# Performance work log

Measured on AMD Instinct MI355X. Metric: run time of the kernel, lower is better.

The kernel has to match this reference:

```python
import math
import jax, jax.numpy as jnp
from jax import lax
import numpy as np

D_MODEL = 2048
BATCH = 8
SEQ = 2048
DEPTH = 4

HEAD_DIM = 64
N_MIXERS = 4
GROUP_WIDTH = D_MODEL // N_MIXERS
N_HEADS = GROUP_WIDTH // HEAD_DIM
NSA_KV_HEADS = 2
NSA_GQA = N_HEADS // NSA_KV_HEADS
CMP_LEN = 32
CMP_STRIDE = 16
SLC_LEN = 64
SLC_TOP = 16
WINDOW = 512
FORCE_BONUS = 1.0e3
N_BUCKETS = 32
MAX_DISTANCE = 1024
CONV_W = 3
CHUNK = 128
Q_BLOCK = 128
D_FF = -(-8 * D_MODEL // (3 * 256)) * 256
NEG_INF = -1.0e30

A_Q_COLS = N_HEADS * HEAD_DIM
A_KV_COLS = 6 * NSA_KV_HEADS * HEAD_DIM
A_GATE_COLS = 3 * N_HEADS
B_COLS = 3 * GROUP_WIDTH
C_COLS = 2 * GROUP_WIDTH
D_COLS = 3 * GROUP_WIDTH
SPLIT_POINTS = (A_Q_COLS, A_Q_COLS + A_KV_COLS, A_Q_COLS + A_KV_COLS + A_GATE_COLS, A_Q_COLS + A_KV_COLS + A_GATE_COLS + B_COLS, A_Q_COLS + A_KV_COLS + A_GATE_COLS + B_COLS + C_COLS)
W_IN_COLS = SPLIT_POINTS[-1] + D_COLS


def rms_norm(x, g, eps=1e-6):
    xf = x.astype(jnp.float32)
    y = xf * lax.rsqrt(jnp.mean(xf * xf, axis=-1, keepdims=True) + eps)
    return (y * g.astype(jnp.float32)).astype(x.dtype)


def layer_norm_noaffine(x, eps=1e-5):
    xf = x.astype(jnp.float32)
    mu = jnp.mean(xf, axis=-1, keepdims=True)
    var = jnp.mean(jnp.square(xf - mu), axis=-1, keepdims=True)
    return ((xf - mu) * lax.rsqrt(var + eps)).astype(x.dtype)


def gelu(x):
    return jax.nn.gelu(x, approximate=True)


def rel_bucket(dist):
    n = jnp.maximum(dist, 0)
    max_exact = N_BUCKETS // 2
    nf = jnp.maximum(n, 1).astype(jnp.float32)
    large = max_exact + (jnp.log(nf / max_exact) / math.log(MAX_DISTANCE / max_exact) * (N_BUCKETS - max_exact)).astype(jnp.int32)
    large = jnp.minimum(large, N_BUCKETS - 1)
    return jnp.where(n < max_exact, n, large)


def rel_bias_heads(dist, table):
    b = table[rel_bucket(dist)].astype(jnp.float32)
    b = jnp.moveaxis(b, -1, 0)
    return b.reshape(NSA_KV_HEADS, NSA_GQA, *dist.shape)


def masked_softmax(s, mask):
    s = jnp.where(mask, s, NEG_INF)
    p = jax.nn.softmax(s, axis=-1)
    return jnp.where(mask, p, 0.0)


def cmp_slc_overlap(n_cmp, n_slc):
    c0 = np.arange(n_cmp)[:, None] * CMP_STRIDE
    s0 = np.arange(n_slc)[None, :] * SLC_LEN
    ov = np.minimum(c0 + CMP_LEN, s0 + SLC_LEN) - np.maximum(c0, s0)
    return (np.maximum(ov, 0) / CMP_LEN).astype(np.float32)


def nsa_attention(q, k_c, v_c, k_s, v_s, k_w, v_w, gates, q_gain, k_gain, cmp_pos, cmp_w1, cmp_w2, rel_table):
    B, T = q.shape[0], q.shape[1]
    G, R, Dh = NSA_KV_HEADS, NSA_GQA, HEAD_DIM
    scale = Dh ** -0.5
    q = rms_norm(q, q_gain).reshape(B, T, G, R, Dh)
    k_s = rms_norm(k_s, k_gain)
    k_w = rms_norm(k_w, k_gain)
    t_pos = jnp.arange(T, dtype=jnp.int32)

    n_cmp = (T - CMP_LEN) // CMP_STRIDE + 1
    blk = np.arange(n_cmp)[:, None] * CMP_STRIDE + np.arange(CMP_LEN)[None, :]

    def compress(z, i):
        zb = z[:, blk] + cmp_pos[i][None, None, :, None, :]
        zb = zb.transpose(0, 1, 3, 2, 4).reshape(B, n_cmp, G, CMP_LEN * Dh)
        return gelu(zb @ cmp_w1[i]) @ cmp_w2[i]

    kc = rms_norm(compress(k_c, 0), k_gain)
    vc = compress(v_c, 1)
    cmp_end = jnp.asarray(blk[:, -1], jnp.int32)
    dist_c = t_pos[:, None] - cmp_end[None, :]
    s_c = jnp.einsum('btgrd,bngd->bgrtn', q, kc).astype(jnp.float32) * scale + rel_bias_heads(dist_c, rel_table)
    p_c = masked_softmax(s_c, dist_c >= 0)
    o_cmp = jnp.einsum('bgrtn,bngd->btgrd', p_c.astype(vc.dtype), vc)

    n_slc = T // SLC_LEN
    top = min(SLC_TOP, n_slc)
    imp = jnp.einsum('bgrtn,nj->bgtj', p_c, jnp.asarray(cmp_slc_overlap(n_cmp, n_slc)))
    j_idx = jnp.arange(n_slc, dtype=jnp.int32)
    cur = t_pos // SLC_LEN
    valid = (j_idx[None, :] * SLC_LEN) <= t_pos[:, None]
    forced = (j_idx[None, :] == 0) | (j_idx[None, :] == cur[:, None]) | (j_idx[None, :] == cur[:, None] - 1)
    score = jnp.where(valid, imp + jnp.where(forced, FORCE_BONUS, 0.0), NEG_INF)
    _, sel = lax.top_k(score, top)

    ks_blk = k_s.reshape(B, n_slc, SLC_LEN, G, Dh).transpose(0, 3, 1, 2, 4)
    vs_blk = v_s.reshape(B, n_slc, SLC_LEN, G, Dh).transpose(0, 3, 1, 2, 4)
    pad = ((0, 0), (WINDOW, 0), (0, 0), (0, 0))
    kw_pad = jnp.pad(k_w, pad)
    vw_pad = jnp.pad(v_w, pad)
    table_g = rel_table.reshape(N_BUCKETS, G, R)
    g_idx = jnp.arange(G)[None, :, None, None, None]
    gather_blocks = jax.vmap(jax.vmap(lambda blocks, ix: blocks[ix]))
    win_len = WINDOW + Q_BLOCK

    def block_fn(qb):
        qs = qb * Q_BLOCK
        qt = qs + jnp.arange(Q_BLOCK, dtype=jnp.int32)
        qblk = lax.dynamic_slice_in_dim(q, qs, Q_BLOCK, axis=1)
        ix = lax.dynamic_slice_in_dim(sel, qs, Q_BLOCK, axis=2)
        ksel = gather_blocks(ks_blk, ix)
        vsel = gather_blocks(vs_blk, ix)
        kpos = ix[..., None] * SLC_LEN + jnp.arange(SLC_LEN, dtype=jnp.int32)
        d_s = qt[None, None, :, None, None] - kpos
        b_s = jnp.moveaxis(table_g[rel_bucket(d_s), g_idx].astype(jnp.float32), -1, 2)
        s_s = jnp.einsum('btgrd,bgtkld->bgrtkl', qblk, ksel).astype(jnp.float32) * scale + b_s
        shp = s_s.shape
        p_s = masked_softmax(s_s.reshape(B, G, R, Q_BLOCK, -1), (d_s >= 0).reshape(B, G, 1, Q_BLOCK, -1)).reshape(shp)
        o_s = jnp.einsum('bgrtkl,bgtkld->btgrd', p_s.astype(vsel.dtype), vsel)
        kw = lax.dynamic_slice_in_dim(kw_pad, qs, win_len, axis=1)
        vw = lax.dynamic_slice_in_dim(vw_pad, qs, win_len, axis=1)
        kp = qs - WINDOW + jnp.arange(win_len, dtype=jnp.int32)
        d_w = qt[:, None] - kp[None, :]
        m_w = (d_w >= 0) & (d_w < WINDOW) & (kp[None, :] >= 0)
        s_w = jnp.einsum('btgrd,bsgd->bgrts', qblk, kw).astype(jnp.float32) * scale + rel_bias_heads(d_w, rel_table)
        p_w = masked_softmax(s_w, m_w)
        o_w = jnp.einsum('bgrts,bsgd->btgrd', p_w.astype(vw.dtype), vw)
        return o_s, o_w

    o_slc, o_win = lax.map(block_fn, jnp.arange(T // Q_BLOCK, dtype=jnp.int32))
    o_slc = jnp.moveaxis(o_slc, 0, 1).reshape(B, T, G, R, Dh)
    o_win = jnp.moveaxis(o_win, 0, 1).reshape(B, T, G, R, Dh)

    g = jax.nn.sigmoid(gates.astype(jnp.float32)).astype(q.dtype).reshape(B, T, G, R, 3)
    o = g[..., 0:1] * o_cmp + g[..., 1:2] * o_slc + g[..., 2:3] * o_win
    return o.reshape(B, T, G * R * Dh)


def short_conv_mixer(cols, conv_w):
    b_gate, c_gate, h = jnp.split(cols, 3, axis=-1)
    z = c_gate * h
    T = z.shape[1]
    zp = jnp.pad(z, ((0, 0), (CONV_W - 1, 0), (0, 0)))
    y = conv_w[0] * zp[:, 0:T]
    for i in range(1, CONV_W):
        y = y + conv_w[i] * zp[:, i:i + T]
    return b_gate * y


def spatial_gating_mixer(cols, sgu_w, sgu_b):
    B, T = cols.shape[0], cols.shape[1]
    u, v = jnp.split(gelu(cols), 2, axis=-1)
    v = layer_norm_noaffine(v).reshape(B, T // CHUNK, CHUNK, N_HEADS, HEAD_DIM)
    w = sgu_w * jnp.asarray(np.tril(np.ones((CHUNK, CHUNK), np.float32)), sgu_w.dtype)
    s = jnp.einsum('hpq,bcqhe->bcphe', w, v) + sgu_b.T[None, None, :, :, None]
    return u * s.reshape(B, T, GROUP_WIDTH)


def stick_breaking_attention(q, k, v):
    B, T, H, Dh = q.shape
    scale = Dh ** -0.5
    outs = []
    for qb in range(T // Q_BLOCK):
        qs, qe = qb * Q_BLOCK, (qb + 1) * Q_BLOCK
        z = jnp.einsum('bthd,bshd->bhts', q[:, qs:qe], k[:, :qe]).astype(jnp.float32) * scale
        mask = jnp.asarray(np.arange(qe)[None, :] < np.arange(qs, qe)[:, None])
        log_beta = jax.nn.log_sigmoid(z)
        log_1m = jnp.where(mask, log_beta - z, 0.0)
        tail = lax.cumsum(log_1m, axis=3, reverse=True) - log_1m
        a = jnp.where(mask, jnp.exp(log_beta + tail), 0.0)
        outs.append(jnp.einsum('bhts,bshd->bthd', a.astype(v.dtype), v[:, :qe]))
    return jnp.concatenate(outs, axis=1).reshape(B, T, H * Dh)


def setup_inputs(seed: int = 0) -> dict:
    key = jax.random.key(seed)
    ks = jax.random.split(key, 18)
    f32 = jnp.float32

    def nrm(k, shape, scale):
        return jax.random.normal(k, shape, f32) * scale

    res_scale = (2 * DEPTH) ** -0.5
    return {
        'x': nrm(ks[0], (BATCH, SEQ, D_MODEL), 1.0),
        'w_in': nrm(ks[1], (DEPTH, D_MODEL, W_IN_COLS), D_MODEL ** -0.5),
        'w_out': nrm(ks[2], (DEPTH, D_MODEL, D_MODEL), D_MODEL ** -0.5 * res_scale),
        'norm_mix': 1.0 + nrm(ks[3], (DEPTH, D_MODEL), 0.05),
        'norm_ffn': 1.0 + nrm(ks[4], (DEPTH, D_MODEL), 0.05),
        'q_gain': 1.0 + nrm(ks[5], (DEPTH, HEAD_DIM), 0.05),
        'k_gain': 1.0 + nrm(ks[6], (DEPTH, HEAD_DIM), 0.05),
        'cmp_pos': nrm(ks[7], (DEPTH, 2, CMP_LEN, HEAD_DIM), 0.1),
        'cmp_w1': nrm(ks[8], (DEPTH, 2, CMP_LEN * HEAD_DIM, HEAD_DIM), (CMP_LEN * HEAD_DIM) ** -0.5),
        'cmp_w2': nrm(ks[9], (DEPTH, 2, HEAD_DIM, HEAD_DIM), HEAD_DIM ** -0.5),
        'rel_table': nrm(ks[10], (N_BUCKETS, N_HEADS), 0.5),
        'conv_w': nrm(ks[11], (DEPTH, CONV_W, GROUP_WIDTH), CONV_W ** -0.5),
        'sgu_w': nrm(ks[12], (DEPTH, N_HEADS, CHUNK, CHUNK), CHUNK ** -0.5),
        'sgu_b': 1.0 + nrm(ks[13], (DEPTH, N_HEADS, CHUNK), 0.1),
        'group_gain': 1.0 + nrm(ks[14], (DEPTH, D_MODEL), 0.05),
        'w_ffn_gate': nrm(ks[15], (DEPTH, D_MODEL, D_FF), D_MODEL ** -0.5),
        'w_ffn_up': nrm(ks[16], (DEPTH, D_MODEL, D_FF), D_MODEL ** -0.5),
        'w_ffn_down': nrm(ks[17], (DEPTH, D_FF, D_MODEL), D_FF ** -0.5 * res_scale),
    }


def reference(x, w_in, w_out, norm_mix, norm_ffn, q_gain, k_gain, cmp_pos, cmp_w1, cmp_w2, rel_table, conv_w, sgu_w, sgu_b, group_gain, w_ffn_gate, w_ffn_up, w_ffn_down):
    B, T = x.shape[0], x.shape[1]
    for l in range(DEPTH):
        h = rms_norm(x, norm_mix[l])
        proj = h @ w_in[l]
        a_q, a_kv, a_g, b_cols, c_cols, d_cols = jnp.split(proj, SPLIT_POINTS, axis=-1)
        kv = a_kv.reshape(B, T, 6, NSA_KV_HEADS, HEAD_DIM)
        o_a = nsa_attention(a_q.reshape(B, T, N_HEADS, HEAD_DIM), kv[:, :, 0], kv[:, :, 1], kv[:, :, 2], kv[:, :, 3], kv[:, :, 4], kv[:, :, 5], a_g.reshape(B, T, N_HEADS, 3), q_gain[l], k_gain[l], cmp_pos[l], cmp_w1[l], cmp_w2[l], rel_table)
        o_b = short_conv_mixer(b_cols, conv_w[l])
        o_c = spatial_gating_mixer(c_cols, sgu_w[l], sgu_b[l])
# ... rest of the reference not shown
```

## Files before the change

kernel.hip:

```cpp
#include <hip/hip_runtime.h>
#include <hip/hip_cooperative_groups.h>
#include <cstdio>
#include <cstdint>
namespace cg = cooperative_groups;
__device__ __forceinline__ int otid() { int t = threadIdx.x; asm volatile("" : "+v"(t)); return t; }
namespace pg8 {
#define PG8_LAS __attribute__((address_space(3)))
typedef unsigned short bf16_t;
typedef short bf16x8 __attribute__((ext_vector_type(8)));
typedef float f32x4 __attribute__((ext_vector_type(4)));
typedef unsigned u32x4 __attribute__((ext_vector_type(4)));
constexpr int BM = 256, BK = 64, HALF = 128, HTB = HALF * BK * 2  , STAGE_BYTES = 8 * HTB, NXCD = 8, WGM = 8;

__host__ __device__ __forceinline__ int lds_byte(int r, int c) { const int st = (r >> 4) * 2 + (c >> 5), rr = r & 15, cc = c & 31, ob = rr * 64 + cc * 2; return st * 1024 + (ob ^ (((ob >> 9) & 1) << 5)); }
__host__ __device__ __forceinline__ void stage_rc(int b, int& R, int& C) { const int st = b / 1024, sb = b % 1024, swz = sb ^ (((sb >> 9) & 1) << 5); R = (st >> 1) * 16 + swz / 64; C = (st & 1) * 32 + (swz % 64) / 2; }
__host__ __device__ __forceinline__ int perm32(int rho) { const int n = rho >> 4, i = rho & 15; return 8 * (i >> 2) + 4 * n + (i & 3); }

struct Unit { int pm, pn; };
struct Gemm { const bf16_t* A; const bf16_t* Bt; int M, N, K; };

struct StaticOrder {
    int nM, nN, nwg, G, c;
    __host__ __device__ void init(int M, int N, int G_, int c_) { nM = M / BM; nN = N / BM; nwg = nM * nN; G = G_; c = c_; }
    __host__ __device__ bool next(int i, Unit& u) const {
// ... 505 lines not shown
    for (int ptl = 0; ptl < 2; ++ptl) {
        bf16_t uraw[2][16];
#pragma unroll
        for (int et = 0; et < 2; ++et)
#pragma unroll
            for (int r = 0; r < 16; ++r) uraw[et][r] = proj[(size_t)(row0 + (ph * 2 + ptl) * 32 + (r & 3) + 8 * (r >> 2) + 4 * hf) * NPJ + C_CU + h * 64 + et * 32 + ql];
        float sbv[16];
#pragma unroll
        for (int r = 0; r < 16; ++r) sbv[r] = sb[(ph * 2 + ptl) * 32 + (r & 3) + 8 * (r >> 2) + 4 * hf];
#pragma unroll
        for (int et = 0; et < 2; ++et)
#pragma unroll
            for (int r = 0; r < 16; ++r) {
                const int pr = (ph * 2 + ptl) * 32 + (r & 3) + 8 * (r >> 2) + 4 * hf; const int col = h * 64 + et * 32 + ql;
                mix[(size_t)(row0 + pr) * DM + 1024 + col] = gelu_tanh(bf2f(uraw[et][r])) * (acc[ptl][et][r] + sbv[r]);
            }
    }
    __syncthreads();
}

__device__ __forceinline__ void compress_unit(const Params& p, const int layer, const int u, LAS unsigned char* lds) {
    const int tid = otid(), lane = tid & 63, wave = tid >> 6;
    const int combo = u >> 3, b = combo >> 2, g = (combo >> 1) & 1, kv = combo & 1, n0 = (u & 7) * 16;
    const bf16_t* proj = (const bf16_t*)(p.ws + WS_PROJ);
    LAS float* red = (LAS float*)lds; LAS float* hid = red + 8 * 17 * 64;
    const int colbase = (kv ? C_VC : C_KC) + g * 64;
    const float* W1 = p.in[I_CW1] + (size_t)(layer * 2 + kv) * 2048 * 64;
    const float* pos = p.in[I_CPOS] + (size_t)(layer * 2 + kv) * 2048;
    const int ql = lane & 31, hf = lane >> 5;
    f32x16 acc[2];
#pragma unroll
    for (int ct = 0; ct < 2; ++ct)
#pragma unroll
        for (int r = 0; r < 16; ++r) acc[ct][r] = 0.f;
#pragma unroll 2
    for (int st = 0; st < 16; ++st) {
        const int l = wave * 4 + (st >> 2), d0 = (st & 3) * 16 + hf * 8;
        bf16x8 A = {0, 0, 0, 0, 0, 0, 0, 0};
        if (ql < 16) { const int t = 16 * (n0 + ql) + l; if (t < T) A = *(const bf16x8*)(proj + (size_t)(b * T + t) * NPJ + colbase + d0); }
        else if (ql == 16) { const f32x4 p0 = *(const f32x4*)(pos + l * 64 + d0), p1 = *(const f32x4*)(pos + l * 64 + d0 + 4); A = pack8(p0[0], p0[1], p0[2], p0[3], p1[0], p1[1], p1[2], p1[3]); }
        const float* wp = W1 + (size_t)(l * 64 + d0) * 64 + ql;
#pragma unroll
        for (int ct = 0; ct < 2; ++ct) {
            float w[8];
#pragma unroll
            for (int j = 0; j < 8; ++j) w[j] = wp[j * 64 + ct * 32];
            acc[ct] = mfma32(A, pack8(w[0], w[1], w[2], w[3], w[4], w[5], w[6], w[7]), acc[ct]);
        }
    }
#pragma unroll
    for (int ct = 0; ct < 2; ++ct)
#pragma unroll
        for (int r = 0; r < 16; ++r) {
            const int row = (r & 3) + 8 * (r >> 2) + 4 * hf;
            if (row <= 16) red[(wave * 17 + row) * 64 + ct * 32 + ql] = acc[ct][r];
        }
    __syncthreads();
    for (int o = tid; o < 1024; o += 512) {
        const int r = o >> 6, cc = o & 63; float s = 0.f;
#pragma unroll
        for (int k = 0; k < 8; ++k) s += red[(k * 17 + r) * 64 + cc] + red[(k * 17 + 16) * 64 + cc];
        hid[o] = gelu_tanh(s);
    }
    __syncthreads();
    const float* W2 = p.in[I_CW2] + (size_t)(layer * 2 + kv) * 64 * 64;
    float w2c[64];
#pragma unroll
    for (int k = 0; k < 64; ++k) w2c[k] = W2[k * 64 + lane];
#pragma unroll
    for (int i = 0; i < 2; ++i) {
        const int r = wave + 8 * i; float s = 0.f;
#pragma unroll
        for (int k = 0; k < 64; k += 4) { const f32x4 hv = *(const LAS f32x4*)(hid + r * 64 + k); s += hv[0] * w2c[k] + hv[1] * w2c[k + 1] + hv[2] * w2c[k + 2] + hv[3] * w2c[k + 3]; }
        const int n = n0 + r;
        if (kv == 0) {
            const float ss = wave_sum(s * s); const float o = s * rsqrtf(ss * (1.f / 64.f) + 1e-6f) * p.in[I_KG][layer * 64 + lane];
            ((bf16_t*)(p.ws + WS_KCN))[(size_t)((b * 2 + g) * 4 + (n >> 5)) * 2048 + (size_t)((lane >> 4) * 64 + ((lane >> 3) & 1) * 32 + (n & 31)) * 8 + (lane & 7)] = bf1(o);
        } else {
            ((bf16_t*)(p.ws + WS_VCT))[(((size_t)(b * 2 + g) * 8 + (n >> 4)) * 64 + lane) * 16 + slot16(n & 15)] = bf1(s);
        }
    }
    __syncthreads();
}
#define PRIO_HI() __builtin_amdgcn_s_setprio(1)
#define PRIO_LO() __builtin_amdgcn_s_setprio(0)
__device__ __forceinline__ f32x16 st_tile(const bf16_t* __restrict__ kp  , const int ldk, const bf16x8 (&qf)[4], const int ql, const int hf) {
    f32x16 s;
#pragma unroll
    for (int r = 0; r < 16; ++r) s[r] = 0.f;
#pragma unroll
    for (int kk = 0; kk < 4; ++kk) { const bf16x8 kf = *(const bf16x8*)(kp + (size_t)ql * ldk + kk * 16 + hf * 8); s = mfma32(kf, qf[kk], s); }
    return s;
}
__device__ __forceinline__ void pv_tile(const bf16_t* __restrict__ vt, const f32x16& pm, f32x16 (&o)[2], const int ql, const int hf) {
#pragma unroll
    for (int kc = 0; kc < 2; ++kc) {
        const bf16x8 pb = pack8(pm[8 * kc + 0], pm[8 * kc + 1], pm[8 * kc + 2], pm[8 * kc + 3], pm[8 * kc + 4], pm[8 * kc + 5], pm[8 * kc + 6], pm[8 * kc + 7]);
#pragma unroll
        for (int dt = 0; dt < 2; ++dt) { const bf16x8 vf = *(const bf16x8*)(vt + ((size_t)(kc * 64 + dt * 32 + ql)) * 16 + hf * 8); o[dt] = mfma32(vf, pb, o[dt]); }
    }
}
__device__ __forceinline__ void osm_tile(f32x16& s, float& m, float& l, f32x16 (&o)[2], const bf16_t* __restrict__ vt, const int ql, const int hf) {
    float mx = s[0];
#pragma unroll
    for (int r = 1; r < 16; ++r) mx = fmaxf(mx, s[r]);
    mx = fmaxf(mx, __shfl_xor(mx, 32));
    const float mn = fmaxf(m, mx); const float alpha = __expf(m - mn); float ps = 0.f;
#pragma unroll
    for (int r = 0; r < 16; ++r) { const float pv = s[r] > -1e29f ? __expf(s[r] - mn) : 0.f; s[r] = pv; ps += pv; }
    l = l * alpha + ps; m = mn;
#pragma unroll
    for (int dt = 0; dt < 2; ++dt)
#pragma unroll
        for (int r = 0; r < 16; ++r) o[dt][r] *= alpha;
    pv_tile(vt, s, o, ql, hf);
}

#define LOADK4L(dst, kptr, ld) do { _Pragma("unroll") for (int kk_ = 0; kk_ < 4; ++kk_) dst[kk_] = *(const bf16x8*)((kptr) + (size_t)ql * (ld) + kk_ * 16 + hf * 8); } while (0)
#define LOADK4F(dst, tptr) do { _Pragma("unroll") for (int kk_ = 0; kk_ < 4; ++kk_) dst[kk_] = *(const bf16x8*)((tptr) + (size_t)(kk_ * 64 + hf * 32 + ql) * 8); } while (0)
#define PIN4(a) do { _Pragma("unroll") for (int i_ = 0; i_ < 4; ++i_) asm volatile("" : "+v"(a[i_])); } while (0)
#define COPY4(d, s_) do { _Pragma("unroll") for (int i_ = 0; i_ < 4; ++i_) d[i_] = s_[i_]; } while (0)
#define LOADV4(dst, vptr) do { _Pragma("unroll") for (int i_ = 0; i_ < 4; ++i_) dst[i_] = *(const bf16x8*)((vptr) + (size_t)(((i_ >> 1) * 64 + (i_ & 1) * 32 + ql) * 16 + hf * 8)); } while (0)
constexpr int TS_N = 2080, TW_N = 576, TBL_H = TS_N + TW_N, TBL_ALL = 8 * TBL_H;
constexpr float LOG2E = 1.4426950408889634f;
__device__ __forceinline__ float ex2(float x) { return __builtin_amdgcn_exp2f(x); }

__device__ __forceinline__ void cmp_unit(const Params& p, const int un, const LAS float* tbl, LAS float* impL  , LAS float* impT  ) {
    const int lane = otid() & 63, ql = lane & 31, hf = lane >> 5;
    const int bg = un & 15, qt = 63 - (un >> 4), b = bg >> 1, g = bg & 1, q0 = qt * 32, tq = q0 + ql; const size_t rowq = (size_t)b * T + tq;
    const bf16_t* proj = (const bf16_t*)(p.ws + WS_PROJ); float* mix = (float*)(p.ws + WS_MIX);
    const bf16_t* QN = (const bf16_t*)(p.ws + WS_QN);
    const bf16_t* Kc = (const bf16_t*)(p.ws + WS_KCN) + (size_t)(b * 2 + g) * 4 * 2048;
    const bf16_t* Vc = (const bf16_t*)(p.ws + WS_VCT) + (size_t)(b * 2 + g) * 8 * 64 * 16;
#pragma unroll
    for (int a = 0; a < 16; ++a) impL[a * 64 + lane] = 0.f;
    bf16_t graw[4];
#pragma unroll
    for (int r4 = 0; r4 < 4; ++r4) graw[r4] = proj[rowq * NPJ + C_AG + (g * 4 + r4) * 3 + 0];
    bf16x8 kA[4], kB[4], vA[4], vB[4];
    LOADK4F(kA, Kc); LOADK4F(kB, Kc + 2048); LOADV4(vA, Vc); LOADV4(vB, Vc + (size_t)2 * 1024);
    PIN4(kA); PIN4(kB); PIN4(vA); PIN4(vB);
    for (int r4 = 0; r4 < 4; ++r4) {
        const int hq = g * 4 + r4; const LAS float* bl = tbl + hq * TBL_H;
        bf16x8 qf[4];
#pragma unroll
        for (int kk = 0; kk < 4; ++kk) qf[kk] = *(const bf16x8*)(QN + rowq * 512 + hq * 64 + kk * 16 + hf * 8);
        float l = 0.f;
        f32x16 o[2];
#pragma unroll
        for (int dt = 0; dt < 2; ++dt)
#pragma unroll
            for (int r = 0; r < 16; ++r) o[dt][r] = 0.f;
        float prev_tile = 0.f;
#pragma unroll 1
        for (int pi = 0; pi < 2; ++pi) {
#pragma unroll
            for (int e = 0; e < 2; ++e) {
                const int kt = 2 * pi + e, ktn = (kt + 2) & 3;
                f32x16 s;
#pragma unroll
                for (int r = 0; r < 16; ++r) s[r] = 0.f;
                if (e == 0) {
                    PRIO_HI();
#pragma unroll
                    for (int kk = 0; kk < 4; ++kk) s = mfma32(kA[kk], qf[kk], s);
                    PRIO_LO();
                    LOADK4F(kA, Kc + (size_t)ktn * 2048);
                } else {
                    PRIO_HI();
#pragma unroll
                    for (int kk = 0; kk < 4; ++kk) s = mfma32(kB[kk], qf[kk], s);
                    PRIO_LO();
                    LOADK4F(kB, Kc + (size_t)ktn * 2048);
                }
                float ps = 0.f;
#pragma unroll
                for (int r = 0; r < 16; ++r) {
                    const int di = tq + 1 - 16 * (kt * 32 + (r & 3) + 8 * (r >> 2) + 4 * hf);
                    s[r] = ex2(s[r] + bl[di > 0 ? di : 0]); ps += s[r];
                }
                l += ps;
                float oth[4];
#pragma unroll
                for (int rg = 0; rg < 4; ++rg) oth[rg] = __shfl_xor(s[4 * rg + 3], 32);
#pragma unroll
                for (int rg = 0; rg < 4; ++rg) {
                    const float prev = hf ? oth[rg] : (rg > 0 ? oth[rg > 0 ? rg - 1 : 0] : prev_tile);
                    impT[(kt * 4 + rg) * 64 + lane] = s[4 * rg] + s[4 * rg + 1] + s[4 * rg + 2] + 0.5f * s[4 * rg + 3] + 0.5f * prev;
                }
                prev_tile = oth[3];
#pragma unroll
                for (int kc = 0; kc < 2; ++kc) {
                    const bf16x8 pb = pack8(s[8 * kc + 0], s[8 * kc + 1], s[8 * kc + 2], s[8 * kc + 3], s[8 * kc + 4], s[8 * kc + 5], s[8 * kc + 6], s[8 * kc + 7]);
#pragma unroll
                    for (int dt = 0; dt < 2; ++dt) o[dt] = mfma32(e == 0 ? vA[kc * 2 + dt] : vB[kc * 2 + dt], pb, o[dt]);
                }
                if (e == 0) LOADV4(vA, Vc + (size_t)(ktn * 2) * 1024); else LOADV4(vB, Vc + (size_t)(ktn * 2) * 1024);
            }
        }
        l += __shfl_xor(l, 32);
        const float inv = l > 0.f ? 1.f / l : 0.f;
#pragma unroll
        for (int a = 0; a < 16; ++a) impL[a * 64 + lane] += impT[a * 64 + lane] * inv;
#pragma unroll
        for (int dt = 0; dt < 2; ++dt)
#pragma unroll
            for (int r = 0; r < 16; ++r) o[dt][r] *= inv;
        const float g0 = sigmoidf_(bf2f(graw[r4]));
#pragma unroll
        for (int dt = 0; dt < 2; ++dt)
#pragma unroll
            for (int rg = 0; rg < 4; ++rg)
                *(f32x4*)(mix + rowq * DM + hq * 64 + dt * 32 + 8 * rg + 4 * hf) = (f32x4){o[dt][4 * rg] * g0, o[dt][4 * rg + 1] * g0, o[dt][4 * rg + 2] * g0, o[dt][4 * rg + 3] * g0};
    }
    {
        const int cur = tq >> 6; float own[16], oth[16];
#pragma unroll
        for (int a = 0; a < 16; ++a) {
            const int j = 2 * a + hf; const bool forced = (j == 0) || (j == cur) || (j == cur - 1);
            own[a] = j <= cur ? impL[a * 64 + lane] + (forced ? 1000.f : 0.f) : -1e30f;
        }
#pragma unroll
        for (int a = 0; a < 16; ++a) { oth[a] = __shfl_xor(own[a], 32); impL[a * 64 + lane] = own[a]; }
        unsigned bits = 0u;
#pragma unroll 1
        for (int a = 0; a < 16; ++a) {
            int rank = 0; const float y = impL[a * 64 + lane]; const int ao = hf ? a + 1 : a;
#pragma unroll
            for (int c = 0; c < 16; ++c) {
                rank += (own[c] > y || (own[c] == y && c < a)) ? 1 : 0;
                rank += (oth[c] > y || (oth[c] == y && c < ao)) ? 1 : 0;
            }
            const int j = 2 * a + hf;
            if (j <= cur && rank < 16) bits |= 1u << j;
        }
        const unsigned msk = bits | (unsigned)__shfl_xor((int)bits, 32);
        if (hf == 0) ((unsigned*)(p.ws + WS_MSK))[(size_t)(b * 2 + g) * T + tq] = msk;
    }
}

__device__ __forceinline__ void osm3_tile(f32x16& s, float& l, f32x16 (&o)[2], const bf16x8 (&vf)[4]) {
    float ps = 0.f;
#pragma unroll
    for (int r = 0; r < 16; ++r) { s[r] = ex2(s[r]); ps += s[r]; }
    l += ps;
    const bf16x8 pb0 = pack8(s[0], s[1], s[2], s[3], s[4], s[5], s[6], s[7]), pb1 = pack8(s[8], s[9], s[10], s[11], s[12], s[13], s[14], s[15]);
    PRIO_HI();
    o[0] = mfma32(vf[0], pb0, o[0]); o[1] = mfma32(vf[1], pb0, o[1]); o[0] = mfma32(vf[2], pb1, o[0]); o[1] = mfma32(vf[3], pb1, o[1]);
    PRIO_LO();
}
__device__ __forceinline__ void slc_next(unsigned& U, int& j, int& sub, const int q0, const bool first) {
    if (!first) { if (j >= 32) return; if (sub == 0 && j * 64 + 32 <= q0 + 31) { sub = 1; return; } }
    sub = 0; if (U) { j = __builtin_ctz(U); U &= U - 1; } else j = 32;
}
__device__ __forceinline__ void ws_unit(const Params& p, const int b, const int hq, const int qt, const LAS float* tbl) {
    const int lane = otid() & 63, ql = lane & 31, hf = lane >> 5;
    const int g = hq >> 2, q0 = qt * 32, tq = q0 + ql; const size_t rowq = (size_t)b * T + tq;
    const bf16_t* proj = (const bf16_t*)(p.ws + WS_PROJ); float* mix = (float*)(p.ws + WS_MIX);
    const bf16_t* KSb = (const bf16_t*)(p.ws + WS_KS) + (size_t)(b * 2 + g) * 64 * 2048;
    const bf16_t* KWb = (const bf16_t*)(p.ws + WS_KW) + (size_t)(b * 2 + g) * 64 * 2048;
    const bf16_t* VSb = (const bf16_t*)(p.ws + WS_VST) + (size_t)(b * 2 + g) * 128 * 64 * 16;
    const bf16_t* VWb = (const bf16_t*)(p.ws + WS_VWT) + (size_t)(b * 2 + g) * 128 * 64 * 16;
    const LAS float* tS = tbl + hq * TBL_H; const LAS float* tW = tS + TS_N;
    const unsigned msk = ((const unsigned*)(p.ws + WS_MSK))[(size_t)(b * 2 + g) * T + tq];
    bf16x8 qf[4];
#pragma unroll
    for (int kk = 0; kk < 4; ++kk) qf[kk] = *(const bf16x8*)((const bf16_t*)(p.ws + WS_QN) + rowq * 512 + hq * 64 + kk * 16 + hf * 8);
    const float graw_s = bf2f(proj[rowq * NPJ + C_AG + hq * 3 + 1]), graw_w = bf2f(proj[rowq * NPJ + C_AG + hq * 3 + 2]);
    f32x16 o[2]; float l = 0.f;
#pragma unroll
    for (int dt = 0; dt < 2; ++dt)
#pragma unroll
        for (int r = 0; r < 16; ++r) o[dt][r] = 0.f;
    bf16x8 kA[4], kB[4], vA[4], vB[4];
    {
        const int ktlo = (q0 > 511 ? q0 - 511 : 0) >> 5;
        LOADK4F(kA, KWb + (size_t)ktlo * 2048); LOADV4(vA, VWb + (size_t)(ktlo * 2) * 1024);
        { const int t1 = ktlo < qt ? ktlo + 1 : qt; LOADK4F(kB, KWb + (size_t)t1 * 2048); LOADV4(vB, VWb + (size_t)(t1 * 2) * 1024); }
        PIN4(kA); PIN4(vA); PIN4(kB); PIN4(vB);
        for (int kt = ktlo; kt <= qt; kt += 2) {
            const int ka = kt + 2 < qt ? kt + 2 : qt, kb = kt + 3 < qt ? kt + 3 : qt;
            {
                f32x16 s;
#pragma unroll
                for (int r = 0; r < 16; ++r) s[r] = 0.f;
                PRIO_HI();
#pragma unroll
                for (int kk = 0; kk < 4; ++kk) s = mfma32(kA[kk], qf[kk], s);
                PRIO_LO();
                LOADK4F(kA, KWb + (size_t)ka * 2048);
                const LAS float* tb = tW + (tq - kt * 32 + 5 - 4 * hf);
#pragma unroll
                for (int r = 0; r < 16; ++r) s[r] += tb[27 - (r & 3) - 8 * (r >> 2)];
                osm3_tile(s, l, o, vA);
                LOADV4(vA, VWb + (size_t)(ka * 2) * 1024);
            }
            {
                const bool real = kt + 1 <= qt;
                f32x16 s;
#pragma unroll
                for (int r = 0; r < 16; ++r) s[r] = 0.f;
                PRIO_HI();
#pragma unroll
                for (int kk = 0; kk < 4; ++kk) s = mfma32(kB[kk], qf[kk], s);
                PRIO_LO();
                LOADK4F(kB, KWb + (size_t)kb * 2048);
                const LAS float* tb = real ? tW + (tq - (kt + 1) * 32 + 5 - 4 * hf) : tS;
#pragma unroll
                for (int r = 0; r < 16; ++r) s[r] += tb[27 - (r & 3) - 8 * (r >> 2)];
                osm3_tile(s, l, o, vB);
                LOADV4(vB, VWb + (size_t)(kb * 2) * 1024);
            }
        }
        const float lt = l + __shfl_xor(l, 32); const float sc = (lt > 0.f ? 1.f / lt : 0.f) * sigmoidf_(graw_w);
        f32x4 c[2][4];
#pragma unroll
        for (int dt = 0; dt < 2; ++dt)
#pragma unroll
            for (int rg = 0; rg < 4; ++rg) c[dt][rg] = *(const f32x4*)(mix + rowq * DM + hq * 64 + dt * 32 + 8 * rg + 4 * hf);
#pragma unroll
        for (int dt = 0; dt < 2; ++dt)
#pragma unroll
            for (int rg = 0; rg < 4; ++rg)
                *(f32x4*)(mix + rowq * DM + hq * 64 + dt * 32 + 8 * rg + 4 * hf) = (f32x4){c[dt][rg][0] + o[dt][4 * rg] * sc, c[dt][rg][1] + o[dt][4 * rg + 1] * sc, c[dt][rg][2] + o[dt][4 * rg + 2] * sc, c[dt][rg][3] + o[dt][4 * rg + 3] * sc};
    }
    {
        l = 0.f;
#pragma unroll
        for (int dt = 0; dt < 2; ++dt)
#pragma unroll
            for (int r = 0; r < 16; ++r) o[dt][r] = 0.f;
        unsigned U = msk;
#pragma unroll
        for (int off = 1; off < 32; off <<= 1) U |= (unsigned)__shfl_xor((int)U, off);
        U = (unsigned)__builtin_amdgcn_readfirstlane((int)U);
        int j0 = 32, s0 = 0; slc_next(U, j0, s0, q0, true);
        int j1 = j0, s1 = s0; slc_next(U, j1, s1, q0, false);
        int j2 = j1, s2 = s1; slc_next(U, j2, s2, q0, false);
        int j3 = j2, s3 = s2; slc_next(U, j3, s3, q0, false);
        if (j0 < 32) {
            const int ka = j0 * 64 + s0 * 32, kb = j1 < 32 ? j1 * 64 + s1 * 32 : ka;
            LOADK4F(kA, KSb + (size_t)(ka >> 5) * 2048); LOADV4(vA, VSb + (size_t)(ka >> 4) * 1024); LOADK4F(kB, KSb + (size_t)(kb >> 5) * 2048); LOADV4(vB, VSb + (size_t)(kb >> 4) * 1024);
            PIN4(kA); PIN4(vA); PIN4(kB); PIN4(vB);
        }
        while (j0 < 32) {
            const int k0 = j0 * 64 + s0 * 32, k1 = j1 * 64 + s1 * 32;
            const int k2 = j2 < 32 ? j2 * 64 + s2 * 32 : k0, k3 = j3 < 32 ? j3 * 64 + s3 * 32 : k0;
            {
                const float madd = ((msk >> j0) & 1u) ? 0.f : -1e30f;
                f32x16 s;
#pragma unroll
                for (int r = 0; r < 16; ++r) s[r] = madd;
                PRIO_HI();
#pragma unroll
                for (int kk = 0; kk < 4; ++kk) s = mfma32(kA[kk], qf[kk], s);
                PRIO_LO();
                LOADK4F(kA, KSb + (size_t)(k2 >> 5) * 2048);
                const LAS float* tb = tS + (tq - k0 + 5 - 4 * hf);
#pragma unroll
                for (int r = 0; r < 16; ++r) s[r] += tb[27 - (r & 3) - 8 * (r >> 2)];
                osm3_tile(s, l, o, vA);
                LOADV4(vA, VSb + (size_t)(k2 >> 4) * 1024);
            }
            {
                const bool real = j1 < 32;
                const float madd = (real && ((msk >> (j1 & 31)) & 1u)) ? 0.f : -1e30f;
                f32x16 s;
#pragma unroll
                for (int r = 0; r < 16; ++r) s[r] = madd;
                PRIO_HI();
#pragma unroll
                for (int kk = 0; kk < 4; ++kk) s = mfma32(kB[kk], qf[kk], s);
                PRIO_LO();
                LOADK4F(kB, KSb + (size_t)(k3 >> 5) * 2048);
                const LAS float* tb = real ? tS + (tq - k1 + 5 - 4 * hf) : tS;
#pragma unroll
                for (int r = 0; r < 16; ++r) s[r] += tb[27 - (r & 3) - 8 * (r >> 2)];
                osm3_tile(s, l, o, vB);
                LOADV4(vB, VSb + (size_t)(k3 >> 4) * 1024);
            }
            j0 = j2; s0 = s2; j1 = j3; s1 = s3;
            j2 = j3; s2 = s3; slc_next(U, j2, s2, q0, false);
            j3 = j2; s3 = s2; slc_next(U, j3, s3, q0, false);
        }
        const float lt = l + __shfl_xor(l, 32); const float sc = (lt > 0.f ? 1.f / lt : 0.f) * sigmoidf_(graw_s);
        f32x4 c[2][4];
#pragma unroll
        for (int dt = 0; dt < 2; ++dt)
#pragma unroll
            for (int rg = 0; rg < 4; ++rg) c[dt][rg] = *(const f32x4*)(mix + rowq * DM + hq * 64 + dt * 32 + 8 * rg + 4 * hf);
#pragma unroll
        for (int dt = 0; dt < 2; ++dt)
#pragma unroll
            for (int rg = 0; rg < 4; ++rg)
                *(f32x4*)(mix + rowq * DM + hq * 64 + dt * 32 + 8 * rg + 4 * hf) = (f32x4){c[dt][rg][0] + o[dt][4 * rg] * sc, c[dt][rg][1] + o[dt][4 * rg + 1] * sc, c[dt][rg][2] + o[dt][4 * rg + 2] * sc, c[dt][rg][3] + o[dt][4 * rg + 3] * sc};
    }
}

__device__ __forceinline__ void sb_unit(const Params& p, const int b, const int h, const int qt) {
    const int lane = otid() & 63, ql = lane & 31, hf = lane >> 5;
    const int q0 = qt * 32, tq = q0 + ql; const size_t rowq = (size_t)b * T + tq;
    float* mix = (float*)(p.ws + WS_MIX);
    const bf16_t* DQ = (const bf16_t*)(p.ws + WS_DQ);
    const bf16_t* DKb = (const bf16_t*)(p.ws + WS_DK) + (size_t)(b * 8 + h) * 64 * 2048;
    const bf16_t* DVb = (const bf16_t*)(p.ws + WS_DVT) + (size_t)(b * 8 + h) * 128 * 64 * 16;
    bf16x8 qf[4];
#pragma unroll
    for (int kk = 0; kk < 4; ++kk) qf[kk] = *(const bf16x8*)(DQ + rowq * 512 + h * 64 + kk * 16 + hf * 8);
    f32x16 o[2];
#pragma unroll
    for (int dt = 0; dt < 2; ++dt)
#pragma unroll
        for (int r = 0; r < 16; ++r) o[dt][r] = 0.f;
    float carry = 0.f;
    bf16x8 kA[4], kB[4], vA[4];
    LOADK4F(kA, DKb + (size_t)qt * 2048);
    PIN4(kA);
    for (int kt = qt; kt >= 0; --kt) {
        const int k0 = kt * 32, kp = kt > 0 ? kt - 1 : 0;
        LOADK4F(kB, DKb + (size_t)kp * 2048); LOADV4(vA, DVb + (size_t)(kt * 2) * 1024);
        f32x16 s;
#pragma unroll
        for (int r = 0; r < 16; ++r) s[r] = 0.f;
        PRIO_HI();
#pragma unroll
        for (int kk = 0; kk < 4; ++kk) s = mfma32(kA[kk], qf[kk], s);
        PRIO_LO();
        float lm[16];
#pragma unroll
        for (int r = 0; r < 16; ++r) {
            const int key = k0 + (r & 3) + 8 * (r >> 2) + 4 * hf; const bool valid = key < tq; const float z = s[r];
            const float sp = fmaxf(z, 0.f) + __logf(1.f + __expf(-fabsf(z)));
            lm[r] = valid ? -sp : 0.f; s[r] = valid ? z - sp : -1e30f;
        }
        float G[4], Go[4];
#pragma unroll
        for (int rg = 0; rg < 4; ++rg) { G[rg] = (lm[4 * rg] + lm[4 * rg + 1]) + (lm[4 * rg + 2] + lm[4 * rg + 3]); Go[rg] = __shfl_xor(G[rg], 32); }
        float after = carry;
#pragma unroll
        for (int rg = 3; rg >= 0; --rg) {
            float tail = after + (hf ? 0.f : Go[rg]);
#pragma unroll
            for (int j = 3; j >= 0; --j) { const int r = 4 * rg + j; const float a = s[r] > -1e29f ? __expf(s[r] + tail) : 0.f; tail += lm[r]; s[r] = a; }
            after += G[rg] + Go[rg];
        }
        carry = after;
#pragma unroll
        for (int kc = 0; kc < 2; ++kc) {
            const bf16x8 pb = pack8(s[8 * kc + 0], s[8 * kc + 1], s[8 * kc + 2], s[8 * kc + 3], s[8 * kc + 4], s[8 * kc + 5], s[8 * kc + 6], s[8 * kc + 7]);
#pragma unroll
            for (int dt = 0; dt < 2; ++dt) o[dt] = mfma32(vA[kc * 2 + dt], pb, o[dt]);
        }
        COPY4(kA, kB);
        if (__all(carry < -105.f ? 1 : 0)) break;
    }
#pragma unroll
    for (int dt = 0; dt < 2; ++dt)
#pragma unroll
        for (int rg = 0; rg < 4; ++rg)
            *(f32x4*)(mix + rowq * DM + 1536 + h * 64 + dt * 32 + 8 * rg + 4 * hf) = (f32x4){o[dt][4 * rg], o[dt][4 * rg + 1], o[dt][4 * rg + 2], o[dt][4 * rg + 3]};
}

__device__ __forceinline__ int rel_bucket_dev(const int n) {
    if (n < 16) return n;
    const float nf = (float)n;
    int large = 16 + (int)(logf(nf / 16.f) / 4.1588830833596715f * 16.f);
    return large < 31 ? large : 31;
}
#define XB_TMO      128
#define XB_XCNT(j)  (256  + 64 * (j))
#define XB_XSUB(j)  (1280 + 64 * (j))
#define XB_XGEN(j)  (2304 + 64 * (j))
#define XB_TOP      3328
#define XB_TOPGEN   3392
#define XCD_BAR_WORDS 3456
#define XB_SPIN_CAP (1u << 18)

__device__ __forceinline__ unsigned xb_ld(unsigned* p)              { return __hip_atomic_load(p, __ATOMIC_RELAXED, __HIP_MEMORY_SCOPE_AGENT); }
__device__ __forceinline__ unsigned xb_add(unsigned* p, unsigned v) { return __hip_atomic_fetch_add(p, v, __ATOMIC_RELAXED, __HIP_MEMORY_SCOPE_AGENT); }
__device__ __forceinline__ unsigned xb_xcc_id() { return (unsigned)__builtin_amdgcn_s_getreg((3 << 11) | 20) & 0xFu; }
#define XB_SPIN(cond, bar) do { unsigned _sp = 0; while (cond) { __builtin_amdgcn_s_sleep(1); \
    if ((++_sp & 255u) == 0u) { if (xb_ld(&(bar)[XB_TMO])) break; if (_sp > XB_SPIN_CAP) { atomicAdd(&(bar)[XB_TMO], 1u); break; } } } } while (0)

struct XcdBarrier {
    unsigned* bar; unsigned x;
    volatile LAS unsigned* st;
};

__device__ __forceinline__ XcdBarrier xcd_barrier_post(unsigned* bar, volatile LAS unsigned* st) {
    XcdBarrier b; b.bar = bar; b.x = xb_xcc_id(); b.st = st;
    if (threadIdx.x == 0) (void)xb_add(&bar[XB_XCNT(b.x)], 1u);
    return b;
}
__device__ __forceinline__ void xcd_barrier_complete(unsigned* bar, unsigned x, unsigned& nloc, unsigned& nx) {
    const unsigned G = gridDim.x * gridDim.y * gridDim.z;
    unsigned sum, cnt, mine, sp = 0u;
    for (;;) {
        sum = 0u; cnt = 0u; mine = 0u;
#pragma unroll
        for (unsigned j = 0; j < 16; ++j) { const unsigned c = xb_ld(&bar[XB_XCNT(j)]); sum += c; cnt += (c > 0u) ? 1u : 0u; mine = (j == x) ? c : mine; }
        if (sum == G) break;
        __builtin_amdgcn_s_sleep(1);
        if ((++sp & 255u) == 0u) { if (xb_ld(&bar[XB_TMO])) break; if (sp > XB_SPIN_CAP) { atomicAdd(&bar[XB_TMO], 1u); break; } }
    }
    nloc = mine > 0u ? mine : 1u; nx = cnt > 0u ? cnt : 1u;
}

__device__ __forceinline__ void xcd_barrier(const XcdBarrier& b) {
    asm volatile("s_waitcnt vmcnt(0)" ::: "memory");
    __syncthreads();
// ... 73 lines not shown
            p.ws = (unsigned char*)gws; p.out = (float*)gout;
        }
#define LAUNDER_IN(i) do { typedef __attribute__((address_space(1))) unsigned char* gp2_t; gp2_t gi_ = (gp2_t)p0.in[i]; asm volatile("" : "+s"(gi_)); p.in[i] = (const float*)gi_; } while (0)
        bf16_t* abuf = (bf16_t*)(p.ws + WS_ABUF);
#ifdef PROBE_SEQ
        constexpr int kSeq[] = PROBE_SEQ; constexpr int kSeqN = sizeof(kSeq) / sizeof(int);
        const int layer = ph / kSeqN; int sp = 0;
#pragma unroll
        for (int i = 0; i < kSeqN; ++i) if (ph % kSeqN == i) sp = kSeq[i];
#else
        const int layer = ph / PH_PER_LAYER, sp = ph % PH_PER_LAYER;
#endif
#ifdef REPEAT_SP
        for (int rep = 0; rep < ((sp == REPEAT_SP) ? 2 : 1); ++rep) {
        __syncthreads();
#endif
        if (sp == 0) {
            LAUNDER_IN(I_X); LAUNDER_IN(I_NMIX); LAUNDER_IN(I_WIN); LAUNDER_IN(I_WOUT); LAUNDER_IN(I_WG); LAUNDER_IN(I_WU); LAUNDER_IN(I_WD);
#ifndef SKIP_P0
            phase_weights(p, layer, lds);
            rmsnorm_rows(layer == 0 ? p.in[I_X] : p.out, p.in[I_NMIX] + (size_t)layer * DM, abuf);
#endif
        } else if (sp == 1) {
            pg8::Gemm g{abuf, (const bf16_t*)(p.ws + WS_WIN), MROWS, NPJ, DM}; pg8::StaticOrder S; S.init(MROWS, NPJ, G, blk);
            EpiF32 E{(bf16_t*)(p.ws + WS_PROJ), NPJ};
#ifndef SKIP_G1
            pg8::gemm_phase<EpiF32, pg8::StaticOrder, true, true>(lds, g, S, E);
            LAUNDER_IN(I_WOUT); LAUNDER_IN(I_WG); LAUNDER_IN(I_WU); LAUNDER_IN(I_WD);
            weights_queue(p, layer, lds, (unsigned*)(p.ws + WS_BAR + 16384 + 4096) + layer * 16);
#endif
        } else if (sp == 2) {
            LAUNDER_IN(I_QG); LAUNDER_IN(I_KG); LAUNDER_IN(I_CONV); LAUNDER_IN(I_SGW); LAUNDER_IN(I_SGB); LAUNDER_IN(I_CPOS); LAUNDER_IN(I_CW1); LAUNDER_IN(I_CW2); LAUNDER_IN(I_REL);
            for (int u = blk; u < 256; u += G) token_prep_unit(p, layer, u);
            for (int u = blk; u < 256; u += G) sgu_unit(p, layer, u, lds);
            for (int u = blk; u < 256; u += G) compress_unit(p, layer, u, lds);
            {
                const int tid = otid();
                if (blk == 0 && tid < 64) {
                    float gq = fabsf(p.in[I_QG][layer * 64 + tid]), gk = fabsf(p.in[I_KG][layer * 64 + tid]);
                    const float r0 = p.in[I_REL][tid], r1 = p.in[I_REL][tid + 64], r2 = p.in[I_REL][tid + 128], r3 = p.in[I_REL][tid + 192];
                    float bm = fmaxf(fmaxf(fabsf(r0), fabsf(r1)), fmaxf(fabsf(r2), fabsf(r3)));
#pragma unroll
                    for (int o = 1; o < 64; o <<= 1) { gq = fmaxf(gq, __shfl_xor(gq, o)); gk = fmaxf(gk, __shfl_xor(gk, o)); }
#pragma unroll
                    for (int o = 8; o < 64; o <<= 1) bm = fmaxf(bm, __shfl_xor(bm, o));
                    if (tid < 8) ((float*)(p.ws + WS_BAR + 16384 + 16384 - 64))[tid] = fminf(64.f * 0.125f * LOG2E * gq * gk + bm * LOG2E, 60.f);
                }
            }
        } else if (sp == 3) {
            LAUNDER_IN(I_REL);
            const int tid = otid(), wave = __builtin_amdgcn_readfirstlane(tid >> 6);
            LAS float* tbl = (LAS float*)lds; const float* m0g = (const float*)(p.ws + WS_BAR + 16384 + 16384 - 64);
            for (int idx = tid; idx < TBL_ALL; idx += 512) {
                const int h = idx / TBL_H, i = idx - h * TBL_H; const bool isS = i < TS_N; const int dist = (isS ? i : i - TS_N) - 32;
                const bool ok = dist >= 0 && (isS || dist < 512);
                tbl[idx] = ok ? p.in[I_REL][rel_bucket_dev(dist) * 8 + h] * LOG2E - m0g[h] : -1e30f;
            }
            __syncthreads();
            const int gw = wave * G + blk, NW = 8 * G;
            if (NW >= 2048 && (G & 7) == 0) {
                if (gw < 1024) {
#ifndef SKIP_NSA
                    cmp_unit(p, gw, tbl, tbl + TBL_ALL + wave * 1024, tbl + TBL_ALL + 8192 + wave * 1024);
#endif
                }
                unsigned* ctr = (unsigned*)(p.ws + WS_BAR + 16384) + (layer * 8 + (blk & 7)) * 16;
                int u = q_grab(ctr);
                while (u < 512) {
                    const int un = q_grab(ctr);
#ifndef SKIP_SB
                    sb_unit(p, blk & 7, u & 7, 63 - (u >> 3));
#endif
                    u = un;
                }
            } else {
                for (int un = gw; un < 1024; un += NW) cmp_unit(p, un, tbl, tbl + TBL_ALL + wave * 1024, tbl + TBL_ALL + 8192 + wave * 1024);
                for (int ud = gw; ud < 4096; ud += NW) { const int bh = ud & 63; sb_unit(p, bh & 7, bh >> 3, 63 - (ud >> 6)); }
            }
        } else if (sp == 4) {
            const int tid = otid(), wave = __builtin_amdgcn_readfirstlane(tid >> 6);
            const LAS float* tbl = (const LAS float*)lds;
            if ((G & 7) == 0) {
                unsigned* ctr = (unsigned*)(p.ws + WS_BAR + 16384 + 8192) + (layer * 8 + (blk & 7)) * 16;
                int u = q_grab(ctr);
                while (u < 512) {
                    const int un = q_grab(ctr);
#ifndef SKIP_WS
                    ws_unit(p, blk & 7, u & 7, 63 - (u >> 3), tbl);
#endif
                    u = un;
                }
            } else {
                const int gw = wave * G + blk, NW = 8 * G;
                for (int uu = gw; uu < 2048; uu += NW) {
                    const int bh = uu & 63, qa = uu >> 6;
                    ws_unit(p, bh & 7, bh >> 3, 63 - qa, tbl);
                    ws_unit(p, bh & 7, bh >> 3, qa, tbl);
                }
            }
        } else if (sp == 5) {
            LAUNDER_IN(I_GG);
#ifndef SKIP_FIN
            finalize_rows(p, layer);
#endif
        } else if (sp == 6) {
            LAUNDER_IN(I_X);
            pg8::Gemm g{abuf, (const bf16_t*)(p.ws + WS_WOUT), MROWS, DM, DM}; pg8::StaticOrder S; S.init(MROWS, DM, G, blk);
            EpiResid E{layer == 0 ? p.in[I_X] : p.out, p.out, DM};
#ifndef SKIP_G2
            pg8::gemm_phase<EpiResid, pg8::StaticOrder, true, true>(lds, g, S, E);
#endif
        } else if (sp == 7) {
            LAUNDER_IN(I_NFFN);
#ifndef SKIP_RN
            rmsnorm_rows(p.out, p.in[I_NFFN] + (size_t)layer * DM, abuf);
#endif
        } else if (sp == 8) {
            pg8::Gemm g{abuf, (const bf16_t*)(p.ws + WS_WGU), MROWS, NGU, DM}; pg8::StaticOrder S; S.init(MROWS, NGU, G, blk);
            EpiSwiglu E{(bf16_t*)(p.ws + WS_PROJ), DFF};
#ifndef SKIP_G3
            pg8::gemm_phase<EpiSwiglu, pg8::StaticOrder, true, true>(lds, g, S, E);
#endif
        } else {
            pg8::Gemm g{(const bf16_t*)(p.ws + WS_PROJ), (const bf16_t*)(p.ws + WS_WDN), MROWS, DM, DFF}; pg8::StaticOrder S; S.init(MROWS, DM, G, blk);
            EpiResid E{p.out, p.out, DM};
#ifndef SKIP_G2
            pg8::gemm_phase<EpiResid, pg8::StaticOrder, true, true>(lds, g, S, E);
#endif
        }
#ifdef REPEAT_SP
        }
#endif
    }
}

extern "C" void kernel_launch(void* const* d_in, const int* in_sizes, int n_in, void* d_out, int out_size, void* d_ws, size_t ws_size, hipStream_t stream) {
    static int grid_blocks = 0;
    if (!grid_blocks) {
        hipFuncSetAttribute((const void*)mk_fwd, hipFuncAttributeMaxDynamicSharedMemorySize, LDS_BYTES);
        int dev = 0, cus = 0, per_cu = 0;
        hipGetDevice(&dev);
        hipDeviceGetAttribute(&cus, hipDeviceAttributeMultiprocessorCount, dev);
        hipOccupancyMaxActiveBlocksPerMultiprocessor(&per_cu, mk_fwd, 512, LDS_BYTES);
        if (per_cu < 1) fprintf(stderr, "occupancy query returned %d\n", per_cu);
        grid_blocks = cus;
    }
    if (ws_size < WS_END) { fprintf(stderr, "workspace too small: %zu < %zu\n", ws_size, (size_t)WS_END); return; }
    Params p{};
    for (int i = 0; i < 18; ++i) p.in[i] = (const float*)d_in[i];
    p.out = (float*)d_out; p.ws = (unsigned char*)d_ws; p.ph_lo = 0; p.ph_hi = N_PHASES;
    void* args[] = {&p};
    (void)hipMemsetAsync((unsigned char*)d_ws + WS_BAR, 0, 32768, stream);
    hipError_t e = hipLaunchCooperativeKernel((void*)mk_fwd, dim3(grid_blocks), dim3(512), args, LDS_BYTES, stream);
    if (e != hipSuccess) fprintf(stderr, "cooperative launch failed: %s (grid %d)\n", hipGetErrorString(e), grid_blocks);
}
```

Before: 7.593 ms.

## Drop MFMA priority bumps and grab window-attention work per block

Removes all s_setprio raise/lower pairs around MFMA sequences in the NSA and stick-breaking attention tiles and restructures the PV product as a loop. In the window/selected attention stage, work is now claimed once per workgroup through an LDS slot and block barrier, with each of the 8 waves handling one head of the same query tile, replacing per-wave atomic grabs. This aims to reduce atomic contention and improve K/V locality across heads sharing a KV group, at the cost of two block-wide barriers per unit and coarser load balancing.

```diff
diff --git a/kernel.hip b/kernel.hip
--- a/kernel.hip
+++ b/kernel.hip
@@ -611,8 +611,6 @@
     }
     __syncthreads();
 }
-#define PRIO_HI() __builtin_amdgcn_s_setprio(1)
-#define PRIO_LO() __builtin_amdgcn_s_setprio(0)
 __device__ __forceinline__ f32x16 st_tile(const bf16_t* __restrict__ kp  , const int ldk, const bf16x8 (&qf)[4], const int ql, const int hf) {
     f32x16 s;
 #pragma unroll
@@ -690,16 +688,12 @@
 #pragma unroll
                 for (int r = 0; r < 16; ++r) s[r] = 0.f;
                 if (e == 0) {
-                    PRIO_HI();
 #pragma unroll
                     for (int kk = 0; kk < 4; ++kk) s = mfma32(kA[kk], qf[kk], s);
-                    PRIO_LO();
                     LOADK4F(kA, Kc + (size_t)ktn * 2048);
                 } else {
-                    PRIO_HI();
 #pragma unroll
                     for (int kk = 0; kk < 4; ++kk) s = mfma32(kB[kk], qf[kk], s);
-                    PRIO_LO();
                     LOADK4F(kB, Kc + (size_t)ktn * 2048);
                 }
                 float ps = 0.f;
@@ -773,10 +767,12 @@
 #pragma unroll
     for (int r = 0; r < 16; ++r) { s[r] = ex2(s[r]); ps += s[r]; }
     l += ps;
-    const bf16x8 pb0 = pack8(s[0], s[1], s[2], s[3], s[4], s[5], s[6], s[7]), pb1 = pack8(s[8], s[9], s[10], s[11], s[12], s[13], s[14], s[15]);
-    PRIO_HI();
-    o[0] = mfma32(vf[0], pb0, o[0]); o[1] = mfma32(vf[1], pb0, o[1]); o[0] = mfma32(vf[2], pb1, o[0]); o[1] = mfma32(vf[3], pb1, o[1]);
-    PRIO_LO();
+#pragma unroll
+    for (int kc = 0; kc < 2; ++kc) {
+        const bf16x8 pb = pack8(s[8 * kc + 0], s[8 * kc + 1], s[8 * kc + 2], s[8 * kc + 3], s[8 * kc + 4], s[8 * kc + 5], s[8 * kc + 6], s[8 * kc + 7]);
+#pragma unroll
+        for (int dt = 0; dt < 2; ++dt) o[dt] = mfma32(vf[kc * 2 + dt], pb, o[dt]);
+    }
 }
 __device__ __forceinline__ void slc_next(unsigned& U, int& j, int& sub, const int q0, const bool first) {
     if (!first) { if (j >= 32) return; if (sub == 0 && j * 64 + 32 <= q0 + 31) { sub = 1; return; } }
@@ -813,10 +809,8 @@
                 f32x16 s;
 #pragma unroll
                 for (int r = 0; r < 16; ++r) s[r] = 0.f;
-                PRIO_HI();
 #pragma unroll
                 for (int kk = 0; kk < 4; ++kk) s = mfma32(kA[kk], qf[kk], s);
-                PRIO_LO();
                 LOADK4F(kA, KWb + (size_t)ka * 2048);
                 const LAS float* tb = tW + (tq - kt * 32 + 5 - 4 * hf);
 #pragma unroll
@@ -829,10 +823,8 @@
                 f32x16 s;
 #pragma unroll
                 for (int r = 0; r < 16; ++r) s[r] = 0.f;
-                PRIO_HI();
 #pragma unroll
                 for (int kk = 0; kk < 4; ++kk) s = mfma32(kB[kk], qf[kk], s);
-                PRIO_LO();
                 LOADK4F(kB, KWb + (size_t)kb * 2048);
                 const LAS float* tb = real ? tW + (tq - (kt + 1) * 32 + 5 - 4 * hf) : tS;
 #pragma unroll
@@ -880,10 +872,8 @@
                 f32x16 s;
 #pragma unroll
                 for (int r = 0; r < 16; ++r) s[r] = madd;
-                PRIO_HI();
 #pragma unroll
                 for (int kk = 0; kk < 4; ++kk) s = mfma32(kA[kk], qf[kk], s);
-                PRIO_LO();
                 LOADK4F(kA, KSb + (size_t)(k2 >> 5) * 2048);
                 const LAS float* tb = tS + (tq - k0 + 5 - 4 * hf);
 #pragma unroll
@@ -897,10 +887,8 @@
                 f32x16 s;
 #pragma unroll
                 for (int r = 0; r < 16; ++r) s[r] = madd;
-                PRIO_HI();
 #pragma unroll
                 for (int kk = 0; kk < 4; ++kk) s = mfma32(kB[kk], qf[kk], s);
-                PRIO_LO();
                 LOADK4F(kB, KSb + (size_t)(k3 >> 5) * 2048);
                 const LAS float* tb = real ? tS + (tq - k1 + 5 - 4 * hf) : tS;
 #pragma unroll
@@ -951,10 +939,8 @@
         f32x16 s;
 #pragma unroll
         for (int r = 0; r < 16; ++r) s[r] = 0.f;
-        PRIO_HI();
 #pragma unroll
         for (int kk = 0; kk < 4; ++kk) s = mfma32(kA[kk], qf[kk], s);
-        PRIO_LO();
         float lm[16];
 #pragma unroll
         for (int r = 0; r < 16; ++r) {
@@ -1194,13 +1180,16 @@
             const LAS float* tbl = (const LAS float*)lds;
             if ((G & 7) == 0) {
                 unsigned* ctr = (unsigned*)(p.ws + WS_BAR + 16384 + 8192) + (layer * 8 + (blk & 7)) * 16;
-                int u = q_grab(ctr);
-                while (u < 512) {
-                    const int un = q_grab(ctr);
+                volatile LAS int* slot = (volatile LAS int*)(lds + LDS_BYTES - 64);
+                for (;;) {
+                    if (otid() == 0) slot[0] = (int)__hip_atomic_fetch_add(ctr, 1u, __ATOMIC_RELAXED, __HIP_MEMORY_SCOPE_AGENT);
+                    __syncthreads();
+                    const int u = slot[0];
+                    if (u >= 64) break;
 #ifndef SKIP_WS
-                    ws_unit(p, blk & 7, u & 7, 63 - (u >> 3), tbl);
-#endif
-                    u = un;
+                    ws_unit(p, blk & 7, wave, 63 - u, tbl);
+#endif
+                    __syncthreads();
                 }
             } else {
                 const int gw = wave * G + blk, NW = 8 * G;
```

Result: no change. 7.552 ms (-0.5%).
